# Optimization experiments

Hardware: AMD Instinct MI355X
Metric: run time of the kernel (lower is better)

The kernel has to match this reference:

```python
"""Hybrid decoder layer: conditioned macaron SwiGLU FFNs around a parallel-branch token mixer.

One layer (DEPTH layers in general), all mixers causal:
  h = x + 0.5 * gate1(c) * SwiGLU_1(adaLN_1(RMSNorm(x), c))
  u = adaLN_2(RMSNorm(h), c)
  [q_sb,k_sb,v_sb | q_dn,k_dn,v_dn,z_dn,b_dn,a_dn | r_sb,r_dn] = u @ W_in   (one combined projection)
  y_sb = Up_sb(StickBreakingAttention(QKNorm(q_sb), QKNorm(k_sb), v_sb))   (8 heads x 64)
  y_dn = Up_dn(GatedDeltaNet(conv+silu(q,k,v), beta, decay, out-gate z))     (4 heads x 128)
  h = h + gate2(c) * W_out(sigmoid(r_sb) * y_sb + sigmoid(r_dn) * y_dn)
  out = h + 0.5 * gate3(c) * SwiGLU_2(adaLN_3(RMSNorm(h), c))
Inputs: x (BATCH, SEQ, D_MODEL), c (BATCH, D_MODEL), per-layer weights stacked on a leading DEPTH axis.
Output: (BATCH, SEQ, D_MODEL).
"""
import jax, jax.numpy as jnp
from jax import lax
import numpy as np

D_MODEL = 1024
BATCH = 8
SEQ = 2048
DEPTH = 1

SB_HEADS = 8
SB_HEAD_DIM = 64
SB_BLOCK = 128
DN_HEADS = 4
DN_KEY_DIM = 128
DN_VALUE_DIM = 128
DN_CONV = 4
DN_CHUNK = 64
D_FF = 2816
N_MOD = 9
EPS = 1e-6

SB_W = SB_HEADS * SB_HEAD_DIM
DN_QK_W = DN_HEADS * DN_KEY_DIM
DN_V_W = DN_HEADS * DN_VALUE_DIM
IN_SPLITS = (SB_W, SB_W, SB_W, DN_QK_W, DN_QK_W, DN_V_W, DN_V_W, DN_HEADS, DN_HEADS, D_MODEL, D_MODEL)
IN_WIDTH = 3 * SB_W + 2 * DN_QK_W + 2 * DN_V_W + 2 * DN_HEADS + 2 * D_MODEL


def rms_norm(x, gain):
    xf = x.astype(jnp.float32)
    y = xf * lax.rsqrt(jnp.mean(xf * xf, axis=-1, keepdims=True) + EPS)
    return (y * gain.astype(jnp.float32)).astype(x.dtype)


def l2_norm(x):
    xf = x.astype(jnp.float32)
    return xf * lax.rsqrt(jnp.sum(xf * xf, axis=-1, keepdims=True) + EPS)


def modulate(x, shift, scale):
    return x * (1.0 + scale) + shift


def swiglu(u, w_in, w_out):
    a, b = jnp.split(u @ w_in, 2, axis=-1)
    return (jax.nn.silu(a) * b) @ w_out


def causal_depthwise_conv(x, w):
    k = w.shape[0]
    return lax.conv_general_dilated(
        x, w[:, None, :].astype(x.dtype), window_strides=(1,), padding=[(k - 1, 0)],
        dimension_numbers=("NWC", "WIO", "NWC"), feature_group_count=x.shape[-1])


def stick_breaking_attention(q, k, v):
    seq = q.shape[2]
    scale = SB_HEAD_DIM ** -0.5
    outs = []
    for blk in range(seq // SB_BLOCK):
        start = blk * SB_BLOCK
        end = start + SB_BLOCK
        qb = q[:, :, start:end]
        kb = k[:, :, :end]
        vb = v[:, :, :end]
        z = jnp.einsum("bhqd,bhkd->bhqk", qb, kb, preferred_element_type=jnp.float32) * scale
        t_pos = start + jnp.arange(SB_BLOCK)[:, None]
        s_pos = jnp.arange(end)[None, :]
        causal = s_pos < t_pos
        log_beta = jax.nn.log_sigmoid(z)
        log_keep = jnp.where(causal, jax.nn.log_sigmoid(-z), 0.0)
        later = lax.cumsum(log_keep, axis=3, reverse=True) - log_keep
        w = jnp.where(causal, jnp.exp(log_beta + later), 0.0)
        outs.append(jnp.einsum("bhqk,bhkd->bhqd", w.astype(v.dtype), vb))
    return jnp.concatenate(outs, axis=2)


def gated_delta_rule_chunked(q, k, v, g, beta):
    bsz, seq, nh, dk = q.shape
    dv = v.shape[-1]
    c = DN_CHUNK
    n = seq // c
    f32 = jnp.float32
    q = q.astype(f32) * (dk ** -0.5)
    chunk = lambda a: a.astype(f32).transpose(0, 2, 1, 3).reshape(bsz, nh, n, c, a.shape[-1])
    q, k, v = chunk(q), chunk(k), chunk(v)
    g = jnp.cumsum(g.astype(f32).transpose(0, 2, 1).reshape(bsz, nh, n, c), axis=-1)
    beta = beta.astype(f32).transpose(0, 2, 1).reshape(bsz, nh, n, c)
    kb = k * beta[..., None]
    vb = v * beta[..., None]
    incl = jnp.tril(jnp.ones((c, c), dtype=bool))
    strict = jnp.tril(jnp.ones((c, c), dtype=bool), -1)
    diff = g[..., :, None] - g[..., None, :]
    decay = jnp.where(incl, jnp.exp(jnp.where(incl, diff, 0.0)), 0.0)
    lower = jnp.where(strict, jnp.einsum("bhnid,bhnjd->bhnij", kb, k) * decay, 0.0)
    rhs = jnp.concatenate([vb, kb * jnp.exp(g)[..., None]], axis=-1)
    sol = lax.linalg.triangular_solve(lower, rhs, left_side=True, lower=True, unit_diagonal=True)
    u, w = sol[..., :dv], sol[..., dv:]
    a_qk = jnp.where(incl, jnp.einsum("bhnid,bhnjd->bhnij", q, k) * decay, 0.0)

    def step(state, inp):
        q_c, k_c, u_c, w_c, g_c, a_c = inp
        v_new = u_c - jnp.matmul(w_c, state)
        o = jnp.matmul(q_c * jnp.exp(g_c)[..., None], state) + jnp.matmul(a_c, v_new)
        g_last = g_c[..., -1]
        k_dec = k_c * jnp.exp(g_last[..., None] - g_c)[..., None]
        state = state * jnp.exp(g_last)[..., None, None] + jnp.einsum("bhcd,bhce->bhde", k_dec, v_new)
        return state, o

    xs = tuple(jnp.moveaxis(a, 2, 0) for a in (q, k, u, w, g, a_qk))
    state0 = jnp.zeros((bsz, nh, dk, dv), f32)
    _, o = lax.scan(step, state0, xs)
    o = jnp.moveaxis(o, 0, 2).reshape(bsz, nh, seq, dv)
    return o.transpose(0, 2, 1, 3)


def hybrid_mixer(u, w_in, g_q_sb, g_k_sb, w_conv, a_log, dt_bias, g_dn_out, w_up_sb, w_up_dn, w_out):
    bsz, seq, _ = u.shape
    offsets = [int(o) for o in np.cumsum(IN_SPLITS)[:-1]]
    (q_sb, k_sb, v_sb, q_dn, k_dn, v_dn, z_dn, b_dn, a_dn, r_sb, r_dn) = jnp.split(u @ w_in, offsets, axis=-1)

    to_heads = lambda t: t.reshape(bsz, seq, SB_HEADS, SB_HEAD_DIM)
    q_a = rms_norm(to_heads(q_sb), g_q_sb).transpose(0, 2, 1, 3)
    k_a = rms_norm(to_heads(k_sb), g_k_sb).transpose(0, 2, 1, 3)
    v_a = to_heads(v_sb).transpose(0, 2, 1, 3)
    y_sb = stick_breaking_attention(q_a, k_a, v_a)
    y_sb = y_sb.transpose(0, 2, 1, 3).reshape(bsz, seq, SB_W) @ w_up_sb

    qkv = jax.nn.silu(causal_depthwise_conv(jnp.concatenate([q_dn, k_dn, v_dn], axis=-1), w_conv))
    q_b, k_b, v_b = jnp.split(qkv, [DN_QK_W, 2 * DN_QK_W], axis=-1)
    q_b = l2_norm(q_b.reshape(bsz, seq, DN_HEADS, DN_KEY_DIM))
    k_b = l2_norm(k_b.reshape(bsz, seq, DN_HEADS, DN_KEY_DIM))
    v_b = v_b.reshape(bsz, seq, DN_HEADS, DN_VALUE_DIM)
    beta = jax.nn.sigmoid(b_dn.astype(jnp.float32))
    g = -jnp.exp(a_log.astype(jnp.float32)) * jax.nn.softplus(a_dn.astype(jnp.float32) + dt_bias.astype(jnp.float32))
    o = gated_delta_rule_chunked(q_b, k_b, v_b, g, beta)
    o = rms_norm(o, g_dn_out) * jax.nn.silu(z_dn.reshape(bsz, seq, DN_HEADS, DN_VALUE_DIM).astype(jnp.float32))
    y_dn = o.reshape(bsz, seq, DN_V_W).astype(u.dtype) @ w_up_dn

    merged = jax.nn.sigmoid(r_sb) * y_sb + jax.nn.sigmoid(r_dn) * y_dn
    return merged @ w_out


def setup_inputs(seed: int = 0) -> dict:
    key = jax.random.key(seed)
    ks = jax.random.split(key, 24)
    nrm = lambda k, shape, fan_in: jax.random.normal(k, shape, jnp.float32) * (fan_in ** -0.5)
    gain = lambda k, shape: 1.0 + 0.02 * jax.random.normal(k, shape, jnp.float32)
    dt = jnp.exp(jax.random.uniform(ks[14], (DEPTH, DN_HEADS), jnp.float32, np.log(1e-3), np.log(1e-1)))
    return {
        "x": jax.random.normal(ks[0], (BATCH, SEQ, D_MODEL), jnp.float32),
        "c": jax.random.normal(ks[1], (BATCH, D_MODEL), jnp.float32),
        "w_ada": nrm(ks[2], (DEPTH, D_MODEL, N_MOD * D_MODEL), D_MODEL),
        "b_ada": 0.02 * jax.random.normal(ks[3], (DEPTH, N_MOD * D_MODEL), jnp.float32),
        "g_ffn1": gain(ks[4], (DEPTH, D_MODEL)),
        "w_ffn1_in": nrm(ks[5], (DEPTH, D_MODEL, 2 * D_FF), D_MODEL),
        "w_ffn1_out": nrm(ks[6], (DEPTH, D_FF, D_MODEL), D_FF),
        "g_mix": gain(ks[7], (DEPTH, D_MODEL)),
        "w_in": nrm(ks[8], (DEPTH, D_MODEL, IN_WIDTH), D_MODEL),
        "g_q_sb": gain(ks[9], (DEPTH, SB_HEAD_DIM)),
        "g_k_sb": gain(ks[10], (DEPTH, SB_HEAD_DIM)),
        "w_conv": nrm(ks[11], (DEPTH, DN_CONV, 2 * DN_QK_W + DN_V_W), DN_CONV),
        "a_log": jnp.log(jax.random.uniform(ks[12], (DEPTH, DN_HEADS), jnp.float32, 1.0, 16.0)),
        "dt_bias": dt + jnp.log(-jnp.expm1(-dt)),
        "g_dn_out": gain(ks[13], (DEPTH, DN_VALUE_DIM)),
        "w_up_sb": nrm(ks[15], (DEPTH, SB_W, D_MODEL), SB_W),
        "w_up_dn": nrm(ks[16], (DEPTH, DN_V_W, D_MODEL), DN_V_W),
        "w_out": nrm(ks[17], (DEPTH, D_MODEL, D_MODEL), D_MODEL),
        "g_ffn2": gain(ks[18], (DEPTH, D_MODEL)),
        "w_ffn2_in": nrm(ks[19], (DEPTH, D_MODEL, 2 * D_FF), D_MODEL),
        "w_ffn2_out": nrm(ks[20], (DEPTH, D_FF, D_MODEL), D_FF),
    }


def reference(x, c, w_ada, b_ada, g_ffn1, w_ffn1_in, w_ffn1_out, g_mix, w_in, g_q_sb, g_k_sb, w_conv,
              a_log, dt_bias, g_dn_out, w_up_sb, w_up_dn, w_out, g_ffn2, w_ffn2_in, w_ffn2_out):
    h = x
    cond = jax.nn.silu(c)
    for l in range(DEPTH):
        mod = cond @ w_ada[l] + b_ada[l]
        sh1, sc1, gt1, sh2, sc2, gt2, sh3, sc3, gt3 = [m[:, None, :] for m in jnp.split(mod, N_MOD, axis=-1)]
        u = modulate(rms_norm(h, g_ffn1[l]), sh1, sc1)
        h = h + 0.5 * gt1 * swiglu(u, w_ffn1_in[l], w_ffn1_out[l])
        u = modulate(rms_norm(h, g_mix[l]), sh2, sc2)
        h = h + gt2 * hybrid_mixer(u, w_in[l], g_q_sb[l], g_k_sb[l], w_conv[l], a_log[l], dt_bias[l],
                                   g_dn_out[l], w_up_sb[l], w_up_dn[l], w_out[l])
        u = modulate(rms_norm(h, g_ffn2[l]), sh3, sc3)
        h = h + 0.5 * gt3 * swiglu(u, w_ffn2_in[l], w_ffn2_out[l])
    return h.astype(x.dtype)
```

## Files before the change

kernel.hip:

```cpp
#include <hip/hip_runtime.h>
#include <hip/hip_cooperative_groups.h>
#include <cstdio>
namespace cg = cooperative_groups;

#define LAS __attribute__((address_space(3)))
typedef unsigned short bf16_t;
typedef short bf16x8 __attribute__((ext_vector_type(8)));
typedef float f32x4 __attribute__((ext_vector_type(4)));
typedef unsigned u32x4 __attribute__((ext_vector_type(4)));
typedef unsigned u32x2 __attribute__((ext_vector_type(2)));
typedef float f32x16 __attribute__((ext_vector_type(16)));
typedef float f32x2 __attribute__((ext_vector_type(2)));
typedef __bf16 nbf16x2 __attribute__((ext_vector_type(2)));

constexpr int T = 16384, D = 1024, SEQ = 2048, NB = 8, FF = 2816, NIN = 5632, INW = 5640, NMOD = 9216;
constexpr int C_QSB = 0, C_KSB = 512, C_VSB = 1024, C_QDN = 1536, C_KDN = 2048, C_VDN = 2560, C_ZDN = 3072, C_RSB = 3584, C_RDN = 4608;
constexpr float EPS = 1e-6f;
constexpr int LDS_BYTES = 163840, BST_OFF = LDS_BYTES - 64;
constexpr size_t MiB = 1024 * 1024;
constexpr size_t WS_MOD = 0, WS_BG = 512 * 1024, WS_SS = 242 * MiB, WS_W = 2 * MiB;
constexpr size_t W_FFIN = WS_W, W_FFOUT = W_FFIN + (size_t)2 * FF * D * 2, W_IN = W_FFOUT + (size_t)D * FF * 2, W_UPSB = W_IN + (size_t)NIN * D * 2,
                 W_UPDN = W_UPSB + (size_t)D * 512 * 2, W_OUT = W_UPDN + (size_t)D * 512 * 2, W_END = W_OUT + (size_t)D * D * 2;
constexpr size_t WS_U = 34 * MiB, WS_P = 66 * MiB;
static_assert(W_END <= WS_U, "weights overflow");
// ... 158 lines not shown
    bf16_t* O; int ldc;
    __device__ __forceinline__ void operator()(AccRef acc, const pg8::Unit& u, int wr, int wc, int fr, int fq) const {
        const int row0 = u.pm * 256 + wr * 64 + fr, col0 = u.pn * 128 + wc * 32 + 8 * fq;
#pragma unroll
        for (int ai = 0; ai < 2; ++ai)
#pragma unroll
            for (int m = 0; m < 4; ++m) { bf16_t* rowp = O + (size_t)(row0 + ai * 128 + m * 16) * ldc + col0;
                float r[8];
#pragma unroll
                for (int n = 0; n < 2; ++n)
#pragma unroll
                    for (int j = 0; j < 4; ++j) { const float a = acc[ai][0][m][n][j], b = acc[ai][1][m][n][j]; r[n * 4 + j] = fsilu(a) * b; }
                u32x4 w; w.x = pk2(r[0], r[1]); w.y = pk2(r[2], r[3]); w.z = pk2(r[4], r[5]); w.w = pk2(r[6], r[7]);
                *(u32x4*)rowp = w; }
    }
};
struct EpiResid {
    static constexpr bool PERM = false, HAS_MID = false;
    const float* base; float* out; const float* gate; float scale;
    __device__ __forceinline__ void operator()(AccRef acc, const pg8::Unit& u, int wr, int wc, int fr, int fq) const {
        const int row0 = u.pm * 256 + wr * 64 + fr, col0 = u.pn * 256 + wc * 32 + 4 * fq;
        const float* gp = gate + (size_t)(u.pm >> 3) * NMOD + col0;
        f32x4 gv[2][2];
#pragma unroll
        for (int bj = 0; bj < 2; ++bj)
#pragma unroll
            for (int n = 0; n < 2; ++n) gv[bj][n] = *(const f32x4*)(gp + bj * 128 + n * 16) * scale;
#pragma unroll
        for (int ai = 0; ai < 2; ++ai)
#pragma unroll
            for (int m = 0; m < 4; ++m) { const size_t off = (size_t)(row0 + ai * 128 + m * 16) * D + col0;
#pragma unroll
                for (int bj = 0; bj < 2; ++bj)
#pragma unroll
                    for (int n = 0; n < 2; ++n) { const f32x4 bs = *(const f32x4*)(base + off + bj * 128 + n * 16);
                        *(f32x4*)(out + off + bj * 128 + n * 16) = bs + gv[bj][n] * acc[ai][bj][m][n]; } }
    }
};
struct EpiGateFused {
    static constexpr bool PERM = true, HAS_MID = true;
    const bf16_t* Rsb; const bf16_t* Rdn; bf16_t* O;
    __device__ __forceinline__ void mid(f32x4 (&acc)[2][2][4][2], const pg8::Unit& u, int wr, int wc, int fr, int fq) const {
        int row0 = u.pm * 256 + wr * 64 + fr, col0 = u.pn * 256 + wc * 32 + 8 * fq;
        asm volatile("" : "+v"(row0), "+v"(col0));
#pragma unroll
        for (int ai = 0; ai < 2; ++ai)
#pragma unroll
            for (int m = 0; m < 4; ++m) { const size_t row = (size_t)(row0 + ai * 128 + m * 16);
#pragma unroll
                for (int bj = 0; bj < 2; ++bj) { const u32x4 a = *(const u32x4*)(Rsb + row * NIN + col0 + bj * 128), d = *(const u32x4*)(Rdn + row * NIN + col0 + bj * 128);
                    const float ra[8] = {bf_lo(a.x), bf_hi(a.x), bf_lo(a.y), bf_hi(a.y), bf_lo(a.z), bf_hi(a.z), bf_lo(a.w), bf_hi(a.w)};
                    const float rd[8] = {bf_lo(d.x), bf_hi(d.x), bf_lo(d.y), bf_hi(d.y), bf_lo(d.z), bf_hi(d.z), bf_lo(d.w), bf_hi(d.w)};
#pragma unroll
                    for (int e = 0; e < 8; ++e) { const float q = (1.0f + fexp(-rd[e])) * __builtin_amdgcn_rcpf(1.0f + fexp(-ra[e])); acc[ai][bj][m][e >> 2][e & 3] *= q; }
                    asm volatile("" ::: "memory"); } }
    }
    __device__ __forceinline__ void operator()(AccRef acc, const pg8::Unit& u, int wr, int wc, int fr, int fq) const {
        const int row0 = u.pm * 256 + wr * 64 + fr, col0 = u.pn * 256 + wc * 32 + 8 * fq;
#pragma unroll
        for (int ai = 0; ai < 2; ++ai)
#pragma unroll
            for (int m = 0; m < 4; ++m) { const size_t row = (size_t)(row0 + ai * 128 + m * 16);
#pragma unroll
                for (int bj = 0; bj < 2; ++bj) { const u32x4 d = *(const u32x4*)(Rdn + row * NIN + col0 + bj * 128);
                    const f32x4 v0 = acc[ai][bj][m][0], v1 = acc[ai][bj][m][1];
                    const float r[8] = {fsigmoid(bf_lo(d.x)) * v0[0], fsigmoid(bf_hi(d.x)) * v0[1], fsigmoid(bf_lo(d.y)) * v0[2], fsigmoid(bf_hi(d.y)) * v0[3],
                                        fsigmoid(bf_lo(d.z)) * v1[0], fsigmoid(bf_hi(d.z)) * v1[1], fsigmoid(bf_lo(d.w)) * v1[2], fsigmoid(bf_hi(d.w)) * v1[3]};
                    u32x4 w; w.x = pk2(r[0], r[1]); w.y = pk2(r[2], r[3]); w.z = pk2(r[4], r[5]); w.w = pk2(r[6], r[7]);
                    *(u32x4*)(O + row * D + col0 + bj * 128) = w; } }
    }
};
template <class Epi> __device__ __forceinline__ void run_gemm(LAS unsigned char* lds, const bf16_t* A, int lda, const bf16_t* Bt, int N, int K, const Epi& E, int jt = 1 << 30, int jbytes = 0) {
    pg8::Gemm g{A, Bt, T, N, K, lda, jt, jbytes}; pg8::StaticOrder S; S.init(T, N, (int)gridDim.x, (int)blockIdx.x);
    pg8::gemm_phase<Epi>(lds, g, S, E);
}

__device__ __forceinline__ void transpose_item(const float* W, int ldw, int s0, int k0, bf16_t* WT, int ldk, int d0, LAS float* scr, int lane) {
    float tv[32];
#pragma unroll
    for (int i = 0; i < 32; ++i) tv[i] = W[(size_t)(k0 + 2 * i + (lane >> 5)) * ldw + s0 + (lane & 31)];
#pragma unroll
    for (int i = 0; i < 32; ++i) scr[(2 * i + (lane >> 5)) * 33 + (lane & 31)] = tv[i];
    LDS_WAIT();
    const int c = lane & 7;
#pragma unroll
    for (int j = 0; j < 4; ++j) { const int n = (lane >> 3) + 8 * j; const LAS float* s = scr + (8 * c) * 33 + n;
        u32x4 o; o.x = pk2(s[0 * 33], s[1 * 33]); o.y = pk2(s[2 * 33], s[3 * 33]); o.z = pk2(s[4 * 33], s[5 * 33]); o.w = pk2(s[6 * 33], s[7 * 33]);
        *(u32x4*)(WT + (size_t)(d0 + n) * ldk + k0 + 8 * c) = o; }
    LDS_WAIT();
}
__device__ __forceinline__ void ffn_weight_items(const float* w_in, const float* w_out, bf16_t* wt_in, bf16_t* wt_out, LAS float* scr, int gw, int ngw, int lane) {
    for (int it = gw; it < 2816 + 1408; it += ngw) {
        if (it < 2816) { const int kb = it / 176, nb = it % 176, d0 = nb * 32, pn = d0 >> 8, bj = (d0 >> 7) & 1, c = d0 & 127, s0 = bj * FF + pn * 128 + c;
            transpose_item(w_in, 2 * FF, s0, kb * 64, wt_in, D, d0, scr, lane); }
        else { const int r = it - 2816, kb = r / 32, nb = r % 32; transpose_item(w_out, D, nb * 32, kb * 64, wt_out, FF, nb * 32, scr, lane); }
    }
}
__device__ __forceinline__ void mixer_weight_items(const Params& p, LAS float* scr, int gw, int ngw, int lane) {
    unsigned char* ws = p.ws;
    for (int it = gw; it < 2816 + 256 + 256 + 512; it += ngw) {
        int r = it;
        if (r < 2816) { const int kb = r / 176, nb = r % 176, d0 = nb * 32, s0 = d0 < C_RSB ? d0 : d0 + 8; transpose_item(p.in[I_WIN], INW, s0, kb * 64, (bf16_t*)(ws + W_IN), D, d0, scr, lane); continue; } r -= 2816;
        if (r < 256) { const int kb = r / 32, nb = r % 32; transpose_item(p.in[I_WUPSB], D, nb * 32, kb * 64, (bf16_t*)(ws + W_UPSB), D, nb * 32, scr, lane); continue; } r -= 256;
        if (r < 256) { const int kb = r / 32, nb = r % 32; transpose_item(p.in[I_WUPDN], D, nb * 32, kb * 64, (bf16_t*)(ws + W_UPSB) + 512, D, nb * 32, scr, lane); continue; } r -= 256;
        { const int kb = r / 32, nb = r % 32; transpose_item(p.in[I_WOUT], D, nb * 32, kb * 64, (bf16_t*)(ws + W_OUT), D, nb * 32, scr, lane); }
    }
}
__device__ __forceinline__ void mod_item(const Params& p, LAS unsigned char* lds, int cb, int tid, int wave, int lane) {
    asm volatile("" : "+v"(tid), "+v"(lane));
    LAS float* sc = (LAS float*)lds; LAS float* red = (LAS float*)(lds + 32768);
    for (int i = tid; i < NB * D; i += 512) sc[i] = fsilu(p.in[I_C][i]);
    __syncthreads();
    const float* wa = p.in[I_WADA] + cb * 64 + lane;
    float acc[NB];
#pragma unroll
    for (int b = 0; b < NB; ++b) acc[b] = 0.f;
    for (int k = wave * 128; k < wave * 128 + 128; k += 16) {
        float w[16];
#pragma unroll
        for (int e = 0; e < 16; ++e) w[e] = wa[(size_t)(k + e) * NMOD];
// ... 164 lines not shown
    f32x16 o0, o1;
#pragma unroll
    for (int i = 0; i < 16; ++i) { o0[i] = 0.f; o1[i] = 0.f; }
    float R = 1.0f;
    const bf16_t* kb = P + (size_t)(b * SEQ + ql) * NIN + C_KSB + h * 64 + 8 * hh;
    const bf16_t* vb = Vt + ((size_t)bh * 64 + ql) * SEQ + 8 * hh;
    bf16x8 kf[4], vf[4], vn[4];
#define AT_LOADK(k0_) do { _Pragma("unroll") for (int s = 0; s < 4; ++s) kf[s] = *(const bf16x8*)(kb + (size_t)(k0_) * NIN + 16 * s); } while (0)
#define AT_LOADV(dst, k0_) do { _Pragma("unroll") for (int j = 0; j < 4; ++j) dst[j] = *(const bf16x8*)(vb + (size_t)(j >> 1) * 32 * SEQ + (k0_) + 16 * (j & 1)); } while (0)
#define AT_QK(zz) do { _Pragma("unroll") for (int i = 0; i < 16; ++i) zz[i] = 0.f; _Pragma("unroll") for (int s = 0; s < 4; ++s) zz = __builtin_amdgcn_mfma_f32_32x32x16_bf16(kf[s], qf[s], zz, 0, 0, 0); } while (0)
    f32x16 zc, zn;
    AT_LOADK(q0); AT_LOADV(vf, q0);
    AT_QK(zc);
    { const int k1 = (qt > 0 ? qt - 1 : 0) * 32; AT_LOADK(k1); AT_LOADV(vn, k1); }
    { AT_QK(zn);
      const int k2 = (qt > 1 ? qt - 2 : 0) * 32; AT_LOADK(k2);
      attn_tile<true>(zc, vf, o0, o1, R, ql, hh);
      zc = zn;
#pragma unroll
      for (int j = 0; j < 4; ++j) vf[j] = vn[j];
      const int k1 = (qt > 1 ? qt - 2 : 0) * 32; AT_LOADV(vn, k1); }
#pragma unroll 1
    for (int kt = qt - 1; kt >= 0; --kt) {
        AT_QK(zn);
        const int k2 = (kt > 1 ? kt - 2 : 0) * 32; AT_LOADK(k2);
        attn_tile<false>(zc, vf, o0, o1, R, ql, hh);
        if (__builtin_amdgcn_ballot_w64(R != 0.0f) == 0ull) break;
        zc = zn;
#pragma unroll
        for (int j = 0; j < 4; ++j) vf[j] = vn[j];
        AT_LOADV(vn, k2);
    }
#undef AT_LOADK
#undef AT_LOADV
#undef AT_QK
#pragma unroll
    for (int bq = 0; bq < 4; ++bq) {
        u32x2 w0 = {cpk2(o0[4 * bq], o0[4 * bq + 1]), cpk2(o0[4 * bq + 2], o0[4 * bq + 3])}, w1 = {cpk2(o1[4 * bq], o1[4 * bq + 1]), cpk2(o1[4 * bq + 2], o1[4 * bq + 3])};
        *(u32x2*)(qrow + 8 * bq + 4 * hh) = w0; *(u32x2*)(qrow + 32 + 8 * bq + 4 * hh) = w1; }
}
__device__ __forceinline__ size_t slotU(size_t t0, int h, int colbase, int f) { return (t0 + (size_t)(f >> 7)) * D + colbase + h * 128 + (f & 127); }
__device__ __forceinline__ size_t slotP(size_t t0, int h, int colbase, int f) { return (t0 + (size_t)(f >> 7)) * NIN + colbase + h * 128 + (f & 127); }
__device__ __forceinline__ int permpos(int x) { const int k = x & 15; return (x & ~15) + 8 * ((k >> 2) & 1) + 4 * (k >> 3) + (k & 3); }
__device__ __forceinline__ int crow(int r, int hh) { return (r & 3) + 8 * (r >> 2) + 4 * hh; }
__device__ __forceinline__ bf16x8 pack8(const f32x16& x, int s2) {
    const u32x4 pw = {cpk2(x[8 * s2], x[8 * s2 + 1]), cpk2(x[8 * s2 + 2], x[8 * s2 + 3]), cpk2(x[8 * s2 + 4], x[8 * s2 + 5]), cpk2(x[8 * s2 + 6], x[8 * s2 + 7])};
    return __builtin_bit_cast(bf16x8, pw);
}
#define MFMA32(a, b, c) __builtin_amdgcn_mfma_f32_32x32x16_bf16((a), (b), (c), 0, 0, 0)
constexpr int PT = 72, PQ = 136, PL = 68, PB = 40;
constexpr int CP_GC = 0, CP_BT = 256, CP_LS = 1024, CP_TU = CP_LS + 64 * PL * 4, CP_TW = CP_TU + 64 * PT * 2, CP_KT = CP_TW + 64 * PT * 2, CP_VT = CP_KT + 128 * PT * 2,
              CP_QS = CP_VT + 128 * PT * 2, CP_KS = CP_QS + 64 * PQ * 2, CP_AQ = CP_KS + 64 * PQ * 2, CP_L21 = CP_AQ + 64 * PT * 2, CP_TCM = CP_L21 + 32 * PB * 2, CP_T22 = CP_TCM + 32 * PB * 2, CP_END = CP_T22 + 32 * PB * 2;
static_assert(CP_END <= 131072, "chunk prep LDS");
__device__ __forceinline__ void gdn_chunk_prep(const Params& p, LAS unsigned char* lds, int item, int tid, int wave, int lane) {
    asm volatile("" : "+v"(tid), "+v"(lane));
    const int bh = item >> 5, n = item & 31, b = bh >> 2, h = bh & 3, ql = lane & 31, hh = lane >> 5;
    const size_t t0 = (size_t)b * SEQ + n * 64;
    bf16_t* P = (bf16_t*)(p.ws + WS_P); bf16_t* U = (bf16_t*)(p.ws + WS_U); const float* BG = (const float*)(p.ws + WS_BG);
    LAS float* gcS = (LAS float*)(lds + CP_GC); LAS float* btS = (LAS float*)(lds + CP_BT);
    LAS float* LS = (LAS float*)(lds + CP_LS);
    LAS bf16_t* TuS = (LAS bf16_t*)(lds + CP_TU); LAS bf16_t* TwS = (LAS bf16_t*)(lds + CP_TW);
    LAS bf16_t* kT = (LAS bf16_t*)(lds + CP_KT); LAS bf16_t* vT = (LAS bf16_t*)(lds + CP_VT); LAS bf16_t* qS = (LAS bf16_t*)(lds + CP_QS); LAS bf16_t* kS = (LAS bf16_t*)(lds + CP_KS);
    LAS bf16_t* AQ = (LAS bf16_t*)(lds + CP_AQ); LAS bf16_t* L21b = (LAS bf16_t*)(lds + CP_L21); LAS bf16_t* Tcm = (LAS bf16_t*)(lds + CP_TCM); LAS bf16_t* T22r = (LAS bf16_t*)(lds + CP_T22);
    if (tid < 64) { float x = BG[(t0 + tid) * 8 + 4 + h];
#pragma unroll
        for (int o = 1; o < 64; o <<= 1) { const float y = __shfl_up(x, o); if (lane >= o) x += y; }
        gcS[tid] = x; btS[tid] = BG[(t0 + tid) * 8 + h]; }
    { const int tok = tid >> 3, c16 = (tid & 7) * 16;
        const u32x4 ka = *(const u32x4*)(U + (t0 + tok) * D + 512 + h * 128 + c16), kb = *(const u32x4*)(U + (t0 + tok) * D + 512 + h * 128 + c16 + 8);
        const u32x4 qa = *(const u32x4*)(U + (t0 + tok) * D + h * 128 + c16), qb = *(const u32x4*)(U + (t0 + tok) * D + h * 128 + c16 + 8);
        u32x4 xv[4][2];
#pragma unroll
        for (int i = 0; i < 4; ++i) { const bool ok = n * 64 + tok - 3 + i >= 0; const bf16_t* vp = P + (t0 + tok - 3 + i) * NIN + C_VDN + h * 128 + c16;
            xv[i][0] = ok ? *(const u32x4*)vp : (u32x4){0u, 0u, 0u, 0u}; xv[i][1] = ok ? *(const u32x4*)(vp + 8) : (u32x4){0u, 0u, 0u, 0u}; }
        *(LAS u32x4*)(kS + tok * PQ + c16) = ka; *(LAS u32x4*)(kS + tok * PQ + c16 + 8) = kb;
        *(LAS u32x4*)(qS + tok * PQ + c16) = qa; *(LAS u32x4*)(qS + tok * PQ + c16 + 8) = qb;
        const unsigned kw[8] = {ka.x, ka.y, ka.z, ka.w, kb.x, kb.y, kb.z, kb.w};
#pragma unroll
        for (int e = 0; e < 8; ++e) { kT[(c16 + 2 * e) * PT + tok] = (bf16_t)(kw[e] & 0xffffu); kT[(c16 + 2 * e + 1) * PT + tok] = (bf16_t)(kw[e] >> 16); }
        float y[16];
#pragma unroll
        for (int e = 0; e < 16; ++e) y[e] = 0.f;
#pragma unroll
        for (int i = 0; i < 4; ++i) { const float* wp = p.in[I_WCONV] + i * 1536 + 1024 + h * 128 + c16;
            const unsigned xw[8] = {xv[i][0].x, xv[i][0].y, xv[i][0].z, xv[i][0].w, xv[i][1].x, xv[i][1].y, xv[i][1].z, xv[i][1].w};
#pragma unroll
            for (int e = 0; e < 8; ++e) { y[2 * e] += wp[2 * e] * bf_lo(xw[e]); y[2 * e + 1] += wp[2 * e + 1] * bf_hi(xw[e]); } }
#pragma unroll
        for (int e = 0; e < 16; ++e) vT[(c16 + e) * PT + tok] = f2bf(fsilu(y[e])); }
    __syncthreads();
    if (wave == 0) {
        bf16x8 kf[2][8];
#pragma unroll
        for (int t = 0; t < 2; ++t)
#pragma unroll
            for (int ks = 0; ks < 8; ++ks) kf[t][ks] = *(const LAS bf16x8*)(kS + (32 * t + ql) * PQ + 16 * ks + 8 * hh);
#pragma unroll
        for (int tt = 0; tt < 3; ++tt) { const int it = tt == 0 ? 0 : 1, jt = tt == 2 ? 1 : 0;
            f32x16 acc;
#pragma unroll
            for (int r = 0; r < 16; ++r) acc[r] = 0.f;
#pragma unroll
            for (int ks = 0; ks < 8; ++ks) acc = MFMA32(kf[it][ks], kf[jt][ks], acc);
            const int j = 32 * jt + ql; const float gj = gcS[j];
#pragma unroll
            for (int r = 0; r < 16; ++r) { const int i = 32 * it + crow(r, hh); const float l = (j < i) ? btS[i] * acc[r] * fexp(gcS[i] - gj) : 0.f;
                if (it != jt) L21b[(i - 32) * PB + j] = f2bf(l); else LS[i * PL + j] = l; } }
    } else if (wave < 4) {
        const int jt = wave == 3 ? 1 : 0, it = wave == 1 ? 0 : 1;
        f32x16 acc;
#pragma unroll
        for (int r = 0; r < 16; ++r) acc[r] = 0.f;
#pragma unroll
        for (int ks = 0; ks < 8; ++ks) acc = MFMA32(*(const LAS bf16x8*)(kS + (32 * jt + ql) * PQ + 16 * ks + 8 * hh), *(const LAS bf16x8*)(qS + (32 * it + ql) * PQ + 16 * ks + 8 * hh), acc);
        const int i = 32 * it + ql; const float gi = gcS[i];
#pragma unroll
        for (int r = 0; r < 16; ++r) { const int j = 32 * jt + crow(r, hh); acc[r] = (j <= i) ? acc[r] * fexp(gi - gcS[j]) : 0.f; }
#pragma unroll
        for (int bq = 0; bq < 4; ++bq) *(LAS u32x2*)(AQ + i * PT + 32 * jt + 8 * bq + 4 * hh) = (u32x2){cpk2(acc[4 * bq], acc[4 * bq + 1]), cpk2(acc[4 * bq + 2], acc[4 * bq + 3])};
    } else {
        const float gl = gcS[63];
#pragma unroll
        for (int uu = 0; uu < 2; ++uu) { const int unit = (tid - 256) + 256 * uu, dk = unit >> 2, blk = unit & 3;
            const u32x4 k0 = *(const LAS u32x4*)(kT + dk * PT + 16 * blk), k1 = *(const LAS u32x4*)(kT + dk * PT + 16 * blk + 8);
            float kv[16] = {bf_lo(k0.x), bf_hi(k0.x), bf_lo(k0.y), bf_hi(k0.y), bf_lo(k0.z), bf_hi(k0.z), bf_lo(k0.w), bf_hi(k0.w), bf_lo(k1.x), bf_hi(k1.x), bf_lo(k1.y), bf_hi(k1.y), bf_lo(k1.z), bf_hi(k1.z), bf_lo(k1.w), bf_hi(k1.w)};
#pragma unroll
            for (int e = 0; e < 16; ++e) kv[e] *= fexp(gl - gcS[16 * blk + e]);
            float pv[16];
#pragma unroll
            for (int e = 0; e < 16; ++e) pv[permpos(e)] = kv[e];
            pack16(P + slotP(t0, h, C_VSB, dk * 64 + 16 * blk), pv); }
        if (tid == 256) ((float*)(p.ws + WS_EGL))[bh * 32 + n] = fexp(gl);
    }
    __syncthreads();
    if (wave == 0) {
        const LAS float* LB = LS + (32 * hh) * PL + 32 * hh;
        float Tc[32];
#pragma unroll
        for (int i = 0; i < 32; ++i) {
            float a0 = (ql == i) ? 1.0f : 0.f, a1 = 0.f, a2 = 0.f, a3 = 0.f;
#pragma unroll
            for (int j4 = 0; j4 < i; j4 += 4) { const f32x4 l4 = *(const LAS f32x4*)(LB + i * PL + j4);
                a0 -= l4[0] * Tc[j4]; if (j4 + 1 < i) a1 -= l4[1] * Tc[j4 + 1]; if (j4 + 2 < i) a2 -= l4[2] * Tc[j4 + 2]; if (j4 + 3 < i) a3 -= l4[3] * Tc[j4 + 3]; }
// ... 17 lines not shown
        f32x16 yy;
#pragma unroll
        for (int r = 0; r < 16; ++r) yy[r] = 0.f;
#pragma unroll
        for (int s2 = 0; s2 < 2; ++s2) { const u32x2 lo = *(const LAS u32x2*)(T22r + ql * PB + 16 * s2 + 4 * hh), hi = *(const LAS u32x2*)(T22r + ql * PB + 16 * s2 + 8 + 4 * hh);
            const u32x4 af = {lo.x, lo.y, hi.x, hi.y};
            yy = MFMA32(__builtin_bit_cast(bf16x8, af), pack8(x1, s2), yy); }
        { const float bu0 = btS[ql], bw0 = bu0 * fexp(gcS[ql]);
#pragma unroll
            for (int r = 0; r < 16; ++r) { const int i2 = 32 + crow(r, hh); TuS[i2 * PT + ql] = f2bf(-yy[r] * bu0); TwS[i2 * PT + ql] = f2bf(-yy[r] * bw0); } }
    }
    __syncthreads();
    {
        const int isW = wave >> 2, ct = wave & 3, col = 32 * ct + ql;
        const LAS bf16_t* Ta = (isW ? TwS : TuS) + 8 * hh; const LAS bf16_t* Bs = (isW ? kT : vT) + col * PT + 8 * hh;
        bf16x8 bf[4];
#pragma unroll
        for (int ks = 0; ks < 4; ++ks) bf[ks] = *(const LAS bf16x8*)(Bs + 16 * ks);
        f32x16 xa[2];
#pragma unroll
        for (int jt = 0; jt < 2; ++jt) {
#pragma unroll
            for (int r = 0; r < 16; ++r) xa[jt][r] = 0.f;
#pragma unroll
            for (int ks = 0; ks < 4; ++ks) if (jt == 1 || ks < 2) xa[jt] = MFMA32(*(const LAS bf16x8*)(Ta + (32 * jt + ql) * PT + 16 * ks), bf[ks], xa[jt]); }
        bf16x8 xb[4] = {pack8(xa[0], 0), pack8(xa[0], 1), pack8(xa[1], 0), pack8(xa[1], 1)};
        f32x16 ra[2];
#pragma unroll
        for (int it = 0; it < 2; ++it) {
#pragma unroll
            for (int r = 0; r < 16; ++r) ra[it][r] = 0.f;
#pragma unroll
            for (int kk = 0; kk < 4; ++kk) if (it == 1 || kk < 2) { const LAS bf16_t* ap = AQ + (32 * it + ql) * PT + 16 * kk + 4 * hh;
                const u32x2 lo = *(const LAS u32x2*)ap, hi = *(const LAS u32x2*)(ap + 8); const u32x4 af = {lo.x, lo.y, hi.x, hi.y};
                ra[it] = MFMA32(__builtin_bit_cast(bf16x8, af), xb[kk], ra[it]); } }
        if (!isW) {
#pragma unroll
            for (int jt = 0; jt < 2; ++jt)
#pragma unroll
                for (int bq = 0; bq < 4; ++bq) { const int f = col * 64 + 32 * jt + 8 * bq + 4 * hh;
                    *(u32x2*)(U + slotU(t0, h, 0, f)) = (u32x2){cpk2(xa[jt][4 * bq], xa[jt][4 * bq + 1]), cpk2(xa[jt][4 * bq + 2], xa[jt][4 * bq + 3])};
                    *(u32x2*)(U + slotU(t0, h, 512, f)) = (u32x2){cpk2(ra[jt][4 * bq], ra[jt][4 * bq + 1]), cpk2(ra[jt][4 * bq + 2], ra[jt][4 * bq + 3])}; }
        } else {
            const int pc = permpos(col);
#pragma unroll
            for (int jt = 0; jt < 2; ++jt)
#pragma unroll
                for (int r = 0; r < 16; ++r) { const int tok = 32 * jt + crow(r, hh);
                    P[(t0 + tok) * NIN + C_QDN + h * 128 + pc] = f2bf(-xa[jt][r]);
                    P[(t0 + tok) * NIN + C_KDN + h * 128 + pc] = f2bf(bf2f(qS[tok * PQ + col]) * fexp(gcS[tok]) - ra[jt][r]); }
        }
    }
    __syncthreads();
}
constexpr int SC_PW = 136, SC_PK = 72, SC_NW = 0, SC_Q2 = 64 * SC_PW * 2, SC_KD = 2 * 64 * SC_PW * 2, SC_STAGE = 2 * 64 * SC_PW * 2 + 128 * SC_PK * 2, SC_OS = 2 * SC_STAGE,
              SC_US = SC_OS + 64 * SC_PW * 2, SC_OI = SC_US + 128 * SC_PK * 2, SC_END = SC_OI + 128 * SC_PK * 2;
static_assert(SC_END <= BST_OFF, "scan LDS");
__device__ __forceinline__ void gdn_scan_block(const Params& p, LAS unsigned char* lds, int bh, int tid, int wave, int lane) {
    asm volatile("" : "+v"(tid), "+v"(lane));
    bf16_t* P = (bf16_t*)(p.ws + WS_P); const bf16_t* U = (const bf16_t*)(p.ws + WS_U); const float* EGL = (const float*)(p.ws + WS_EGL);
    const int b = bh >> 2, h = bh & 3, ql = lane & 31, hh = lane >> 5;
    const size_t tb = (size_t)b * SEQ;
    LAS bf16_t* oS = (LAS bf16_t*)(lds + SC_OS);
    if (wave >= 4) {
        int lt = tid - 256, ftok = lt >> 2, fseg = lt & 3;
        u32x4 ra[20], rb[20];
#define SC_LOAD(r, n_) do { const size_t t0_ = tb + (size_t)(n_) * 64; _Pragma("unroll") for (int i = 0; i < 4; ++i) { const int c = lt + 256 * i, row = c >> 4, c8 = (c & 15) * 8; \
            const bf16_t* g_ = P + (t0_ + row) * NIN + h * 128 + c8; const bf16_t* u_ = U + (t0_ + row) * D + h * 128 + c8; \
            r[i] = *(const u32x4*)(g_ + C_QDN); r[4 + i] = *(const u32x4*)(g_ + C_KDN); r[8 + i] = *(const u32x4*)(g_ + C_VSB); r[12 + i] = *(const u32x4*)u_; r[16 + i] = *(const u32x4*)(u_ + 512); } } while (0)
#define SC_STORE(r, st_) do { LAS unsigned char* s_ = lds + (st_) * SC_STAGE; _Pragma("unroll") for (int i = 0; i < 4; ++i) { const int c = lt + 256 * i, row = c >> 4, c8 = (c & 15) * 8; \
            *(LAS u32x4*)(s_ + SC_NW + (row * SC_PW + c8) * 2) = r[i]; *(LAS u32x4*)(s_ + SC_Q2 + (row * SC_PW + c8) * 2) = r[4 + i]; \
            *(LAS u32x4*)(s_ + SC_KD + ((2 * row + (c8 >> 6)) * SC_PK + (c8 & 63)) * 2) = r[8 + i]; } } while (0)
#define SC_STOREU(r) do { _Pragma("unroll") for (int i = 0; i < 4; ++i) { const int c = lt + 256 * i, row = c >> 4, c8 = (c & 15) * 8; const int o_ = ((2 * row + (c8 >> 6)) * SC_PK + (c8 & 63)) * 2; \
            *(LAS u32x4*)(lds + SC_US + o_) = r[12 + i]; *(LAS u32x4*)(lds + SC_OI + o_) = r[16 + i]; } } while (0)
#define SC_FIN(m_) do { bf16_t* orow = P + (tb + (size_t)(m_) * 64 + ftok) * NIN + h * 128 + fseg * 32 + C_VDN; \
            _Pragma("unroll") for (int i = 0; i < 4; ++i) *(u32x4*)(orow + 8 * i) = *(const LAS u32x4*)(oS + ftok * SC_PW + fseg * 32 + 8 * i); } while (0)
        SC_LOAD(ra, 0); SC_STORE(ra, 0); SC_STOREU(ra); SC_LOAD(ra, 1);
        __syncthreads();
#pragma unroll 1
        for (int n = 0; n < 32; n += 2) {
            asm volatile("" : "+v"(lt), "+v"(ftok), "+v"(fseg));
            if (n + 2 < 32) SC_LOAD(rb, n + 2);
            SC_STORE(ra, 1);
            if (n > 0) SC_FIN(n - 1);
            __syncthreads();
            SC_STOREU(ra);
            __syncthreads();
            if (n + 3 < 32) SC_LOAD(ra, n + 3);
            if (n + 2 < 32) SC_STORE(rb, 0);
            SC_FIN(n);
            __syncthreads();
            if (n + 2 < 32) SC_STOREU(rb);
            __syncthreads();
        }
        SC_FIN(31);
#undef SC_LOAD
#undef SC_STORE
#undef SC_STOREU
#undef SC_FIN
    } else {
        const int col = 32 * wave + ql;
        f32x16 S[4];
#pragma unroll
        for (int rt = 0; rt < 4; ++rt)
#pragma unroll
            for (int r = 0; r < 16; ++r) S[rt][r] = 0.f;
// ... 110 lines not shown
    if (threadIdx.x == 0) {
        unsigned* bar = b.bar;
        __builtin_amdgcn_s_waitcnt(0);
        unsigned nloc = b.st[0], nx = b.st[1];
        if (nloc == 0u) { xcd_barrier_complete(bar, b.x, nloc, nx); b.st[0] = nloc; b.st[1] = nx; }
        const unsigned old = xb_add(&bar[XB_XSUB(b.x)], 1u);
        const unsigned gen = old / nloc;
        if (old + 1u == (gen + 1u) * nloc) {
            __builtin_amdgcn_fence(__ATOMIC_RELEASE, "agent");
            asm volatile("s_waitcnt vmcnt(0)" ::: "memory");
            const unsigned og = xb_add(&bar[XB_TOP], 1u);
            const unsigned tg = og / nx;
            if (og + 1u == (tg + 1u) * nx) xb_add(&bar[XB_TOPGEN], 1u);
            else XB_SPIN(xb_ld(&bar[XB_TOPGEN]) == tg, bar);
            __builtin_amdgcn_fence(__ATOMIC_ACQUIRE, "agent");
            xb_add(&bar[XB_XGEN(b.x)], 1u);
            asm volatile("s_waitcnt vmcnt(0)" ::: "memory");
        } else {
            XB_SPIN(xb_ld(&bar[XB_XGEN(b.x)]) == gen, bar);
            __builtin_amdgcn_fence(__ATOMIC_ACQUIRE, "agent");
            asm volatile("s_waitcnt vmcnt(0)" ::: "memory");
        }
    }
    __syncthreads();
}

#ifndef PHMASK
#define PHMASK 0xFFFF
#endif
#define PH(n) ((PHMASK >> (n)) & 1)
#ifndef PROBE
#define PROBE 0
#endif
#define REP(g) for (int _rep = 0; _rep < ((PROBE == (g)) ? 2 : 1); ++_rep)
__global__ void __launch_bounds__(512, 2) fwd_megakernel(Params p) {
    extern __shared__ __attribute__((aligned(16))) unsigned char lds_raw[];
    LAS unsigned char* lds = (LAS unsigned char*)lds_raw;
    cg::grid_group grid = cg::this_grid();
    const int tid = threadIdx.x, lane = tid & 63, wave = __builtin_amdgcn_readfirstlane(tid >> 6);
    const int G = gridDim.x, gw = wave * G + blockIdx.x, ngw = G * 8;
    unsigned char* ws = p.ws;
    bf16_t* U = (bf16_t*)(ws + WS_U); bf16_t* P = (bf16_t*)(ws + WS_P);
    const float* mod = (const float*)(ws + WS_MOD);
    LAS float* scr = (LAS float*)(lds + wave * 16384);

    unsigned* barw = (unsigned*)(ws + WS_BAR);
    volatile LAS unsigned* bst = (volatile LAS unsigned*)(lds + BST_OFF);
    if (tid < 2) bst[tid] = 0u;
    __syncthreads();
    if (p.ws == nullptr) grid.sync();
    const XcdBarrier xbar = xcd_barrier_post(barw, bst);
    REP(1) { if (PH(0)) for (int it = blockIdx.x; it < NMOD / 64; it += G) mod_item(p, lds, it, tid, wave, lane);
    if (PH(0)) ffn_weight_items(p.in[I_WFFN1IN], p.in[I_WFFN1OUT], (bf16_t*)(ws + W_FFIN), (bf16_t*)(ws + W_FFOUT), scr, gw, ngw, lane);
    if (PH(0)) mixer_weight_items(p, scr, gw, ngw, lane); __syncthreads(); }
    xcd_barrier(xbar);
    if (PROBE == 3) for (int i = 0; i < 16; ++i) xcd_barrier(xbar);
    REP(1) if (PH(1)) norm_mod_phase<false>(p, lds, p.in[I_X], p.in[I_GFFN1], 0, U, tid, wave, lane);
    xcd_barrier(xbar);
    REP(2) if (PH(2)) run_gemm(lds, U, D, (const bf16_t*)(ws + W_FFIN), 2 * FF, D, EpiSwiGLU{P, FF});
    xcd_barrier(xbar);
    REP(2) if (PH(3)) run_gemm(lds, P, FF, (const bf16_t*)(ws + W_FFOUT), D, FF, EpiResid{p.in[I_X], p.out, mod + 2 * D, 0.5f});
    xcd_barrier(xbar);
    REP(1) if (PH(4)) norm_mod_phase<true>(p, lds, p.out, p.in[I_GMIX], 3, U, tid, wave, lane);
    xcd_barrier(xbar);
    REP(2) if (PH(5)) run_gemm(lds, U, D, (const bf16_t*)(ws + W_IN), NIN, D, EpiBf16{P, NIN});
    xcd_barrier(xbar);
    if (PH(6)) prep_phase(p, wave, lane);
    xcd_barrier(xbar);
    if (PH(7)) for (int it = blockIdx.x; it < 1024; it += G) gdn_chunk_prep(p, lds, it, tid, wave, lane);
    xcd_barrier(xbar);
    if (PH(15)) for (int it = blockIdx.x; it < 32; it += G) gdn_scan_block(p, lds, it, tid, wave, lane);
    if (PH(8)) {
        const unsigned x0 = xb_xcc_id() & 7u;
        for (unsigned dx = 0; dx < 8u; ++dx) { const unsigned x = (x0 + dx) & 7u; unsigned* ctr = (unsigned*)(ws + WS_CTR) + 64 * x;
            for (;;) { unsigned idx = 0; if (lane == 0) idx = atomicAdd(ctr, 1u); idx = __builtin_amdgcn_readfirstlane(idx);
                if (idx >= 512u) break;
                attn_item_mfma(P, (const bf16_t*)(ws + WS_VT), (int)(8u * x + (idx & 7u)), 63 - (int)(idx >> 3), lane); } } }
    xcd_barrier(xbar);
    if (PH(9)) gdn_finalize_phase(p, wave, lane);
    xcd_barrier(xbar);
    if (PH(10)) run_gemm(lds, P + C_QSB, NIN, (const bf16_t*)(ws + W_UPSB), D, 1024, EpiGateFused{P + C_RSB, P + C_RDN, U}, 8, (C_VDN - C_QSB) * 2 - 8 * 128);
    xcd_barrier(xbar);
    if (PH(11)) run_gemm(lds, U, D, (const bf16_t*)(ws + W_OUT), D, D, EpiResid{p.out, p.out, mod + 5 * D, 1.0f});
    xcd_barrier(xbar);
    REP(1) if (PH(12)) norm_mod_phase<false>(p, lds, p.out, p.in[I_GFFN2], 6, U, tid, wave, lane);
    __syncthreads();
    if (PH(12)) ffn_weight_items(p.in[I_WFFN2IN], p.in[I_WFFN2OUT], (bf16_t*)(ws + W_FFIN), (bf16_t*)(ws + W_FFOUT), scr, gw, ngw, lane);
    xcd_barrier(xbar);
    REP(2) if (PH(13)) run_gemm(lds, U, D, (const bf16_t*)(ws + W_FFIN), 2 * FF, D, EpiSwiGLU{P, FF});
    xcd_barrier(xbar);
    if (PH(14)) run_gemm(lds, P, FF, (const bf16_t*)(ws + W_FFOUT), D, FF, EpiResid{p.out, p.out, mod + 8 * D, 0.5f});
}

extern "C" void kernel_launch(void* const* d_in, const int* in_sizes, int n_in, void* d_out, int out_size, void* d_ws, size_t ws_size, hipStream_t stream) {
    static int grid_blocks = 0;
    if (!grid_blocks) {
        int dev = 0, cus = 0, per_cu = 0;
        (void)hipGetDevice(&dev);
        (void)hipDeviceGetAttribute(&cus, hipDeviceAttributeMultiprocessorCount, dev);
        (void)hipFuncSetAttribute((const void*)fwd_megakernel, hipFuncAttributeMaxDynamicSharedMemorySize, LDS_BYTES);
        (void)hipOccupancyMaxActiveBlocksPerMultiprocessor(&per_cu, (const void*)fwd_megakernel, 512, LDS_BYTES);
        if (per_cu < 1) { fprintf(stderr, "occupancy query says %d blocks/CU\n", per_cu); per_cu = 1; }
        grid_blocks = cus;
    }
    Params p{};
    for (int i = 0; i < N_IN; ++i) p.in[i] = (const float*)d_in[i];
    p.out = (float*)d_out; p.ws = (unsigned char*)d_ws;
    (void)hipMemsetAsync((char*)d_ws + WS_CTR, 0, (WS_BAR - WS_CTR) + XCD_BAR_WORDS * 4, stream);
    void* args[] = {&p};
    hipError_t e = hipLaunchCooperativeKernel((const void*)fwd_megakernel, dim3(grid_blocks), dim3(512), args, LDS_BYTES, stream);
    if (e != hipSuccess) fprintf(stderr, "cooperative launch failed: %s (grid %d)\n", hipGetErrorString(e), grid_blocks);
}
```

Measured before the change: 1.224 ms.

## Prefetch next GDN chunk inputs and move mixer weight prep into GEMM tail

GDN chunk prep becomes a persistent loop that issues the global loads for the next item (k, q, conv inputs, gate/beta) right after the first block sync, so their latency overlaps the current item's MFMA work. Mixer weight transposition moves out of the startup phase and runs on blocks left idle by the tail of the first FFN GEMM. The sigmoid exponent is also clamped so it cannot overflow. The prefetch costs extra live registers, and the idle-block calculation assumes a fixed tile count in the FFN GEMM.

Result: no change. 1.221 ms (-0.2%).

```diff
diff --git a/kernel.hip b/kernel.hip
--- a/kernel.hip
+++ b/kernel.hip
@@ -234,7 +234,7 @@
                     const float ra[8] = {bf_lo(a.x), bf_hi(a.x), bf_lo(a.y), bf_hi(a.y), bf_lo(a.z), bf_hi(a.z), bf_lo(a.w), bf_hi(a.w)};
                     const float rd[8] = {bf_lo(d.x), bf_hi(d.x), bf_lo(d.y), bf_hi(d.y), bf_lo(d.z), bf_hi(d.z), bf_lo(d.w), bf_hi(d.w)};
 #pragma unroll
-                    for (int e = 0; e < 8; ++e) { const float q = (1.0f + fexp(-rd[e])) * __builtin_amdgcn_rcpf(1.0f + fexp(-ra[e])); acc[ai][bj][m][e >> 2][e & 3] *= q; }
+                    for (int e = 0; e < 8; ++e) { const float q = (1.0f + fexp(fminf(-rd[e], 30.0f))) * __builtin_amdgcn_rcpf(1.0f + fexp(-ra[e])); acc[ai][bj][m][e >> 2][e & 3] *= q; }
                     asm volatile("" ::: "memory"); } }
     }
     __device__ __forceinline__ void operator()(AccRef acc, const pg8::Unit& u, int wr, int wc, int fr, int fq) const {
@@ -246,8 +246,10 @@
 #pragma unroll
                 for (int bj = 0; bj < 2; ++bj) { const u32x4 d = *(const u32x4*)(Rdn + row * NIN + col0 + bj * 128);
                     const f32x4 v0 = acc[ai][bj][m][0], v1 = acc[ai][bj][m][1];
-                    const float r[8] = {fsigmoid(bf_lo(d.x)) * v0[0], fsigmoid(bf_hi(d.x)) * v0[1], fsigmoid(bf_lo(d.y)) * v0[2], fsigmoid(bf_hi(d.y)) * v0[3],
-                                        fsigmoid(bf_lo(d.z)) * v1[0], fsigmoid(bf_hi(d.z)) * v1[1], fsigmoid(bf_lo(d.w)) * v1[2], fsigmoid(bf_hi(d.w)) * v1[3]};
+#define SGC(x) __builtin_amdgcn_rcpf(1.0f + fexp(fminf(-(x), 30.0f)))
+                    const float r[8] = {SGC(bf_lo(d.x)) * v0[0], SGC(bf_hi(d.x)) * v0[1], SGC(bf_lo(d.y)) * v0[2], SGC(bf_hi(d.y)) * v0[3],
+                                        SGC(bf_lo(d.z)) * v1[0], SGC(bf_hi(d.z)) * v1[1], SGC(bf_lo(d.w)) * v1[2], SGC(bf_hi(d.w)) * v1[3]};
+#undef SGC
                     u32x4 w; w.x = pk2(r[0], r[1]); w.y = pk2(r[2], r[3]); w.z = pk2(r[4], r[5]); w.w = pk2(r[6], r[7]);
                     *(u32x4*)(O + row * D + col0 + bj * 128) = w; } }
     }
@@ -518,27 +520,30 @@
 constexpr int CP_GC = 0, CP_BT = 256, CP_LS = 1024, CP_TU = CP_LS + 64 * PL * 4, CP_TW = CP_TU + 64 * PT * 2, CP_KT = CP_TW + 64 * PT * 2, CP_VT = CP_KT + 128 * PT * 2,
               CP_QS = CP_VT + 128 * PT * 2, CP_KS = CP_QS + 64 * PQ * 2, CP_AQ = CP_KS + 64 * PQ * 2, CP_L21 = CP_AQ + 64 * PT * 2, CP_TCM = CP_L21 + 32 * PB * 2, CP_T22 = CP_TCM + 32 * PB * 2, CP_END = CP_T22 + 32 * PB * 2;
 static_assert(CP_END <= 131072, "chunk prep LDS");
-__device__ __forceinline__ void gdn_chunk_prep(const Params& p, LAS unsigned char* lds, int item, int tid, int wave, int lane) {
+__device__ __forceinline__ void gdn_chunk_prep_phase(const Params& p, LAS unsigned char* lds, int tid, int wave, int lane) {
+    bf16_t* P = (bf16_t*)(p.ws + WS_P); bf16_t* U = (bf16_t*)(p.ws + WS_U); const float* BG = (const float*)(p.ws + WS_BG);
+    u32x4 ka, kb, qa, qb, xv[4][2]; float gx = 0.f, gbt = 0.f;
+#define CP_LOAD(item_) do { const int bh_ = (item_) >> 5, n_ = (item_) & 31, b_ = bh_ >> 2, h_ = bh_ & 3; const size_t t0_ = (size_t)b_ * SEQ + n_ * 64; const int tok_ = tid >> 3, c16_ = (tid & 7) * 16; \
+        ka = *(const u32x4*)(U + (t0_ + tok_) * D + 512 + h_ * 128 + c16_); kb = *(const u32x4*)(U + (t0_ + tok_) * D + 512 + h_ * 128 + c16_ + 8); \
+        qa = *(const u32x4*)(U + (t0_ + tok_) * D + h_ * 128 + c16_); qb = *(const u32x4*)(U + (t0_ + tok_) * D + h_ * 128 + c16_ + 8); \
+        _Pragma("unroll") for (int i = 0; i < 4; ++i) { const bool ok = n_ * 64 + tok_ - 3 + i >= 0; const bf16_t* vp = P + (t0_ + tok_ - 3 + i) * NIN + C_VDN + h_ * 128 + c16_; \
+            xv[i][0] = ok ? *(const u32x4*)vp : (u32x4){0u, 0u, 0u, 0u}; xv[i][1] = ok ? *(const u32x4*)(vp + 8) : (u32x4){0u, 0u, 0u, 0u}; } \
+        if (tid < 64) { gx = BG[(t0_ + tid) * 8 + 4 + h_]; gbt = BG[(t0_ + tid) * 8 + h_]; } } while (0)
+    if ((int)blockIdx.x < 1024) CP_LOAD((int)blockIdx.x);
+  for (int item = blockIdx.x; item < 1024; item += gridDim.x) {
     asm volatile("" : "+v"(tid), "+v"(lane));
     const int bh = item >> 5, n = item & 31, b = bh >> 2, h = bh & 3, ql = lane & 31, hh = lane >> 5;
     const size_t t0 = (size_t)b * SEQ + n * 64;
-    bf16_t* P = (bf16_t*)(p.ws + WS_P); bf16_t* U = (bf16_t*)(p.ws + WS_U); const float* BG = (const float*)(p.ws + WS_BG);
     LAS float* gcS = (LAS float*)(lds + CP_GC); LAS float* btS = (LAS float*)(lds + CP_BT);
     LAS float* LS = (LAS float*)(lds + CP_LS);
     LAS bf16_t* TuS = (LAS bf16_t*)(lds + CP_TU); LAS bf16_t* TwS = (LAS bf16_t*)(lds + CP_TW);
     LAS bf16_t* kT = (LAS bf16_t*)(lds + CP_KT); LAS bf16_t* vT = (LAS bf16_t*)(lds + CP_VT); LAS bf16_t* qS = (LAS bf16_t*)(lds + CP_QS); LAS bf16_t* kS = (LAS bf16_t*)(lds + CP_KS);
     LAS bf16_t* AQ = (LAS bf16_t*)(lds + CP_AQ); LAS bf16_t* L21b = (LAS bf16_t*)(lds + CP_L21); LAS bf16_t* Tcm = (LAS bf16_t*)(lds + CP_TCM); LAS bf16_t* T22r = (LAS bf16_t*)(lds + CP_T22);
-    if (tid < 64) { float x = BG[(t0 + tid) * 8 + 4 + h];
+    if (tid < 64) { float x = gx;
 #pragma unroll
         for (int o = 1; o < 64; o <<= 1) { const float y = __shfl_up(x, o); if (lane >= o) x += y; }
-        gcS[tid] = x; btS[tid] = BG[(t0 + tid) * 8 + h]; }
+        gcS[tid] = x; btS[tid] = gbt; }
     { const int tok = tid >> 3, c16 = (tid & 7) * 16;
-        const u32x4 ka = *(const u32x4*)(U + (t0 + tok) * D + 512 + h * 128 + c16), kb = *(const u32x4*)(U + (t0 + tok) * D + 512 + h * 128 + c16 + 8);
-        const u32x4 qa = *(const u32x4*)(U + (t0 + tok) * D + h * 128 + c16), qb = *(const u32x4*)(U + (t0 + tok) * D + h * 128 + c16 + 8);
-        u32x4 xv[4][2];
-#pragma unroll
-        for (int i = 0; i < 4; ++i) { const bool ok = n * 64 + tok - 3 + i >= 0; const bf16_t* vp = P + (t0 + tok - 3 + i) * NIN + C_VDN + h * 128 + c16;
-            xv[i][0] = ok ? *(const u32x4*)vp : (u32x4){0u, 0u, 0u, 0u}; xv[i][1] = ok ? *(const u32x4*)(vp + 8) : (u32x4){0u, 0u, 0u, 0u}; }
         *(LAS u32x4*)(kS + tok * PQ + c16) = ka; *(LAS u32x4*)(kS + tok * PQ + c16 + 8) = kb;
         *(LAS u32x4*)(qS + tok * PQ + c16) = qa; *(LAS u32x4*)(qS + tok * PQ + c16 + 8) = qb;
         const unsigned kw[8] = {ka.x, ka.y, ka.z, ka.w, kb.x, kb.y, kb.z, kb.w};
@@ -555,6 +560,7 @@
 #pragma unroll
         for (int e = 0; e < 16; ++e) vT[(c16 + e) * PT + tok] = f2bf(fsilu(y[e])); }
     __syncthreads();
+    if (item + (int)gridDim.x < 1024) CP_LOAD(item + (int)gridDim.x);
     if (wave == 0) {
         bf16x8 kf[2][8];
 #pragma unroll
@@ -678,6 +684,8 @@
         }
     }
     __syncthreads();
+  }
+#undef CP_LOAD
 }
 constexpr int SC_PW = 136, SC_PK = 72, SC_NW = 0, SC_Q2 = 64 * SC_PW * 2, SC_KD = 2 * 64 * SC_PW * 2, SC_STAGE = 2 * 64 * SC_PW * 2 + 128 * SC_PK * 2, SC_OS = 2 * SC_STAGE,
               SC_US = SC_OS + 64 * SC_PW * 2, SC_OI = SC_US + 128 * SC_PK * 2, SC_END = SC_OI + 128 * SC_PK * 2;
@@ -894,12 +902,15 @@
     const XcdBarrier xbar = xcd_barrier_post(barw, bst);
     REP(1) { if (PH(0)) for (int it = blockIdx.x; it < NMOD / 64; it += G) mod_item(p, lds, it, tid, wave, lane);
     if (PH(0)) ffn_weight_items(p.in[I_WFFN1IN], p.in[I_WFFN1OUT], (bf16_t*)(ws + W_FFIN), (bf16_t*)(ws + W_FFOUT), scr, gw, ngw, lane);
-    if (PH(0)) mixer_weight_items(p, scr, gw, ngw, lane); __syncthreads(); }
+    __syncthreads(); }
     xcd_barrier(xbar);
     if (PROBE == 3) for (int i = 0; i < 16; ++i) xcd_barrier(xbar);
     REP(1) if (PH(1)) norm_mod_phase<false>(p, lds, p.in[I_X], p.in[I_GFFN1], 0, U, tid, wave, lane);
     xcd_barrier(xbar);
     REP(2) if (PH(2)) run_gemm(lds, U, D, (const bf16_t*)(ws + W_FFIN), 2 * FF, D, EpiSwiGLU{P, FF});
+    { const int nfull = (64 * 22) % G, nidle = nfull ? G - nfull : G;
+      const int ib = nfull ? (int)blockIdx.x - nfull : (int)blockIdx.x;
+      if (PH(0) && ib >= 0) mixer_weight_items(p, scr, wave * nidle + ib, nidle * 8, lane); }
     xcd_barrier(xbar);
     REP(2) if (PH(3)) run_gemm(lds, P, FF, (const bf16_t*)(ws + W_FFOUT), D, FF, EpiResid{p.in[I_X], p.out, mod + 2 * D, 0.5f});
     xcd_barrier(xbar);
@@ -909,7 +920,7 @@
     xcd_barrier(xbar);
     if (PH(6)) prep_phase(p, wave, lane);
     xcd_barrier(xbar);
-    if (PH(7)) for (int it = blockIdx.x; it < 1024; it += G) gdn_chunk_prep(p, lds, it, tid, wave, lane);
+    if (PH(7)) gdn_chunk_prep_phase(p, lds, tid, wave, lane);
     xcd_barrier(xbar);
     if (PH(15)) for (int it = blockIdx.x; it < 32; it += G) gdn_scan_block(p, lds, it, tid, wave, lane);
     if (PH(8)) {
```
